# Kernel tuning notes

Measured on AMD Instinct MI355X. Metric: run time of the kernel, lower is better.

Reference implementation:

```python
import jax, jax.numpy as jnp
from jax import lax
import numpy as np

D_MODEL = 1024
BATCH = 8
SEQ = 2048
DEPTH = 2
DEC_BATCH = 128
DEC_SEQ = 8

N_META = 16
EPS = 1e-6
D_FF = 2816
N_BRANCH = 4
BRANCH_WIDTH = 256

DN_HEADS = 4
DN_DK = 64
DN_DV = 64
DN_QK = DN_HEADS * DN_DK
DN_VW = DN_HEADS * DN_DV
DN_CONV = 4
DN_CHUNK = 64

S5_WIDTH = 256
S5_GROUP = 16
S5_GROUPS = S5_WIDTH // S5_GROUP
S5_STATE = 64

LRU_WIDTH = 256
LRU_BLOCKS = 4
LRU_BLOCK = LRU_WIDTH // LRU_BLOCKS
LRU_CONV = 4
LRU_C = 8.0

CV_WIDTH = 256
CV_KERNEL = 31

IN_SIZES = (DN_QK, DN_QK, DN_VW, DN_VW, DN_HEADS, DN_HEADS, S5_WIDTH, LRU_WIDTH, LRU_WIDTH, CV_WIDTH, CV_WIDTH, N_BRANCH * D_MODEL)
N_IN = 2 * DN_QK + 2 * DN_VW + 2 * DN_HEADS + S5_WIDTH + 2 * LRU_WIDTH + 2 * CV_WIDTH + N_BRANCH * D_MODEL


def rmsnorm(x, g):
    xf = x.astype(jnp.float32)
    y = xf * lax.rsqrt(jnp.mean(xf * xf, axis=-1, keepdims=True) + EPS)
    return (y * g.astype(jnp.float32)).astype(x.dtype)


def layernorm(x, g, b):
    xf = x.astype(jnp.float32)
    xc = xf - jnp.mean(xf, axis=-1, keepdims=True)
    y = xc * lax.rsqrt(jnp.mean(xc * xc, axis=-1, keepdims=True) + EPS)
    return (y * g.astype(jnp.float32) + b.astype(jnp.float32)).astype(x.dtype)


def l2norm(x):
    return x * lax.rsqrt(jnp.sum(x * x, axis=-1, keepdims=True) + EPS)


def swiglu(x, w_gu, w_down):
    gate, up = jnp.split(x @ w_gu, 2, axis=-1)
    return (jax.nn.silu(gate) * up) @ w_down


def causal_dwconv(buf, x, w):
    k_width, ch = w.shape
    xf = jnp.concatenate([buf.astype(x.dtype), x], axis=1)
    y = lax.conv_general_dilated(xf, w[:, None, :].astype(x.dtype), window_strides=(1,), padding='VALID',
                                 dimension_numbers=('NWC', 'WIO', 'NWC'), feature_group_count=ch)
    return y, xf[:, xf.shape[1] - (k_width - 1):]


def linear_scan(a, b):
    def combine(e1, e2):
        a1, b1 = e1
        a2, b2 = e2
        return a1 * a2, a2 * b1 + b2
    return lax.associative_scan(combine, (a, b), axis=1)[1]


def to_chunks(a, n, c):
    bsz, _, h = a.shape[:3]
    a = a.reshape(bsz, n, c, h, *a.shape[3:])
    return jnp.moveaxis(jnp.moveaxis(a, 1, 0), 3, 2)


def gated_delta_rule(q, k, v, g, beta, s0):
    bsz, t, h, dk = q.shape
    dv = v.shape[-1]
    c = min(DN_CHUNK, t)
    pad = (-t) % c
    n = (t + pad) // c

    def lpad(a):
        return jnp.pad(a, [(0, 0), (pad, 0)] + [(0, 0)] * (a.ndim - 2))

    qc = to_chunks(lpad(q * dk ** -0.5), n, c)
    kc = to_chunks(lpad(k), n, c)
    vc = to_chunks(lpad(v), n, c)
    bc = to_chunks(lpad(beta), n, c)
    gc = jnp.cumsum(to_chunks(lpad(g), n, c), axis=-1)
    causal = jnp.tril(jnp.ones((c, c), bool))
    strict = jnp.tril(jnp.ones((c, c), bool), -1)
    diff = gc[..., :, None] - gc[..., None, :]
    decay = jnp.where(causal, jnp.exp(jnp.where(causal, diff, 0.0)), 0.0)
    kb = kc * bc[..., None]
    lower = jnp.where(strict, jnp.einsum('nbhid,nbhjd->nbhij', kb, kc) * decay, 0.0)
    rhs = jnp.concatenate([vc * bc[..., None], kb * jnp.exp(gc)[..., None]], axis=-1)
    sol = lax.linalg.triangular_solve(lower + jnp.eye(c, dtype=q.dtype), rhs, left_side=True, lower=True)
    u_c, w_c = sol[..., :dv], sol[..., dv:]
    intra = jnp.where(causal, jnp.einsum('nbhid,nbhjd->nbhij', qc, kc) * decay, 0.0)

    def step(s, inp):
        qi, ki, ui, wi, ai, gi = inp
        v_new = ui - jnp.einsum('bhck,bhkv->bhcv', wi, s)
        o = (jnp.einsum('bhck,bhkv->bhcv', qi * jnp.exp(gi)[..., None], s)
             + jnp.einsum('bhij,bhjv->bhiv', ai, v_new))
        g_last = gi[..., -1]
        k_dec = ki * jnp.exp(g_last[..., None] - gi)[..., None]
        s = s * jnp.exp(g_last)[..., None, None] + jnp.einsum('bhck,bhcv->bhkv', k_dec, v_new)
        return s, o

    s_fin, o = lax.scan(step, s0, (qc, kc, u_c, w_c, intra, gc))
    o = jnp.moveaxis(jnp.moveaxis(o, 2, 3), 0, 1).reshape(bsz, n * c, h, dv)[:, pad:]
    return o, s_fin


def delta_branch(q_in, k_in, v_in, z, b_in, a_in, conv_buf, s0, conv_w, a_log, dt_bias, norm_g):
    bsz, t, _ = q_in.shape
    f32 = jnp.float32
    qkv, new_buf = causal_dwconv(conv_buf, jnp.concatenate([q_in, k_in, v_in], axis=-1), conv_w)
    qkv = jax.nn.silu(qkv.astype(f32))
    q, k, v = jnp.split(qkv, [DN_QK, 2 * DN_QK], axis=-1)
    q = l2norm(q.reshape(bsz, t, DN_HEADS, DN_DK))
    k = l2norm(k.reshape(bsz, t, DN_HEADS, DN_DK))
    v = v.reshape(bsz, t, DN_HEADS, DN_DV)
    beta = jax.nn.sigmoid(b_in.astype(f32))
    g = -jnp.exp(a_log.astype(f32)) * jax.nn.softplus(a_in.astype(f32) + dt_bias.astype(f32))
    o, s_new = gated_delta_rule(q, k, v, g, beta, s0.astype(f32))
    o = o * lax.rsqrt(jnp.mean(o * o, axis=-1, keepdims=True) + EPS) * norm_g.astype(f32)
    o = o * jax.nn.silu(z.astype(f32).reshape(bsz, t, DN_HEADS, DN_DV))
    return o.reshape(bsz, t, DN_VW).astype(q_in.dtype), new_buf, s_new.astype(s0.dtype)


def s5_branch(u, h0_re, h0_im, lam_re, lam_im, log_step, b_re, b_im, c_re, c_im, d_skip, w_glu, b_glu):
    bsz, t, _ = u.shape
    f32 = jnp.float32
    uf = u.astype(f32).reshape(bsz, t, S5_GROUPS, S5_GROUP)
    lam_re = lam_re.astype(f32)
    lam_im = lam_im.astype(f32)
    dt = jnp.exp(log_step.astype(f32))[:, None]
    mag = jnp.exp(lam_re * dt)
    lb_re = mag * jnp.cos(lam_im * dt)
    lb_im = mag * jnp.sin(lam_im * dt)
    den = lam_re * lam_re + lam_im * lam_im
    cf_re = ((lb_re - 1.0) * lam_re + lb_im * lam_im) / den
    cf_im = (lb_im * lam_re - (lb_re - 1.0) * lam_im) / den
    bu_re = jnp.einsum('btgc,gpc->btgp', uf, b_re.astype(f32))
    bu_im = jnp.einsum('btgc,gpc->btgp', uf, b_im.astype(f32))
    x_re = cf_re * bu_re - cf_im * bu_im
    x_im = cf_re * bu_im + cf_im * bu_re
    h0r = h0_re.astype(f32)
    h0i = h0_im.astype(f32)
    x_re = x_re.at[:, 0].add(lb_re * h0r - lb_im * h0i)
    x_im = x_im.at[:, 0].add(lb_re * h0i + lb_im * h0r)
    a_re = jnp.broadcast_to(lb_re, x_re.shape)
    a_im = jnp.broadcast_to(lb_im, x_im.shape)

    def combine(e1, e2):
        a1r, a1i, b1r, b1i = e1
        a2r, a2i, b2r, b2i = e2
        return (a1r * a2r - a1i * a2i, a1r * a2i + a1i * a2r,
                a2r * b1r - a2i * b1i + b2r, a2r * b1i + a2i * b1r + b2i)

    _, _, h_re, h_im = lax.associative_scan(combine, (a_re, a_im, x_re, x_im), axis=1)
    y = (jnp.einsum('btgp,gcp->btgc', h_re, c_re.astype(f32)) - jnp.einsum('btgp,gcp->btgc', h_im, c_im.astype(f32))
         + d_skip.astype(f32).reshape(S5_GROUPS, S5_GROUP) * uf)
    y = jax.nn.gelu(y.reshape(bsz, t, S5_WIDTH))
    ga, gb = jnp.split(y @ w_glu.astype(f32) + b_glu.astype(f32), 2, axis=-1)
    out = ga * jax.nn.sigmoid(gb)
    return out.astype(u.dtype), h_re[:, -1].astype(h0_re.dtype), h_im[:, -1].astype(h0_im.dtype)


def lru_branch(x_in, gate_in, conv_buf, h0, conv_w, conv_b, w_a, b_a, w_x, b_x, lam):
    bsz, t, _ = x_in.shape
    f32 = jnp.float32
    xc, new_buf = causal_dwconv(conv_buf, x_in, conv_w)
    xf = xc.astype(f32) + conv_b.astype(f32)
    xb = xf.reshape(bsz, t, LRU_BLOCKS, LRU_BLOCK)
    r = jax.nn.sigmoid(jnp.einsum('btnc,ncd->btnd', xb, w_a.astype(f32)).reshape(bsz, t, LRU_WIDTH) + b_a.astype(f32))
    i = jax.nn.sigmoid(jnp.einsum('btnc,ncd->btnd', xb, w_x.astype(f32)).reshape(bsz, t, LRU_WIDTH) + b_x.astype(f32))
    log_a = -LRU_C * r * jax.nn.softplus(-lam.astype(f32))
    a = jnp.exp(log_a)
    b = jnp.sqrt(-jnp.expm1(2.0 * log_a)) * (i * xf)
    b = b.at[:, 0].add(a[:, 0] * h0.astype(f32))
    h = linear_scan(a, b)
    out = h * jax.nn.gelu(gate_in.astype(f32))
    return out.astype(x_in.dtype), new_buf, h[:, -1].astype(h0.dtype)


def conv_branch(val, gate, conv_buf, conv_w, conv_b, ln_g, ln_b):
    glu = val * jax.nn.sigmoid(gate)
    y, new_buf = causal_dwconv(conv_buf, glu, conv_w)
    y = layernorm(y + conv_b.astype(y.dtype), ln_g, ln_b)
    return jax.nn.silu(y), new_buf


def decoder_layer(x, st, p):
    s_dn, s_dnc, s_re, s_im, s_lru, s_lruc, s_cv = st
    x = x + 0.5 * swiglu(rmsnorm(x, p['ffn1_norm']), p['ffn1_w_gu'], p['ffn1_w_down'])
    u = rmsnorm(x, p['mix_norm'])
    z = u @ p['w_in']
    dq, dk, dv, dz, db, da, su, lx, lg, cval, cgate, zg = jnp.split(z, np.cumsum(IN_SIZES)[:-1].tolist(), axis=-1)
    oa, n_dnc, n_dn = delta_branch(dq, dk, dv, dz, db, da, s_dnc, s_dn, p['dn_conv_w'], p['dn_a_log'],
                                   p['dn_dt_bias'], p['dn_norm'])
    ob, n_re, n_im = s5_branch(su, s_re, s_im, p['s5_lam_re'], p['s5_lam_im'], p['s5_log_step'], p['s5_b_re'],
                               p['s5_b_im'], p['s5_c_re'], p['s5_c_im'], p['s5_d'], p['s5_w_glu'], p['s5_b_glu'])
    oc, n_lruc, n_lru = lru_branch(lx, lg, s_lruc, s_lru, p['lru_conv_w'], p['lru_conv_b'], p['lru_w_a'],
                                   p['lru_b_a'], p['lru_w_x'], p['lru_b_x'], p['lru_lam'])
    od, n_cv = conv_branch(cval, cgate, s_cv, p['cv_conv_w'], p['cv_conv_b'], p['cv_ln_g'], p['cv_ln_b'])
    branches = jnp.stack([oa, ob, oc, od], axis=-2)
    proj = jnp.einsum('btnc,ncd->btnd', branches, p['w_branch'])
    gates = jax.nn.sigmoid(zg.reshape(*zg.shape[:-1], N_BRANCH, D_MODEL))
    x = x + jnp.sum(gates * proj, axis=-2) @ p['w_out']
    x = x + 0.5 * swiglu(rmsnorm(x, p['ffn2_norm']), p['ffn2_w_gu'], p['ffn2_w_down'])
    return x, (n_dn, n_dnc, n_re, n_im, n_lru, n_lruc, n_cv)
# ... rest of the reference not shown
```

## Files before the change

### kernel.hip

```cpp
#include <hip/hip_runtime.h>
#include <hip/hip_bf16.h>
#include <hip/hip_cooperative_groups.h>
#include <cstdio>
namespace cg = cooperative_groups;

typedef unsigned short u16;
using bf16x8 = __attribute__((ext_vector_type(8))) short;
using f32x4 = __attribute__((ext_vector_type(4))) float;
using u32x4 = __attribute__((ext_vector_type(4))) unsigned int;
#define DEV __device__ __forceinline__

struct P { const float* in[46]; float* out; char* ws; };

constexpr int NTOK = 17536, TP = 2064, NPR = 16512, ZW = 2304, MT = 137;
constexpr size_t OFF_X = 65536;
constexpr size_t OFF_W = OFF_X + (size_t)NTOK * 1024 * 4;
constexpr size_t W_GU1 = 0, W_DN1 = 5767168, W_INM = 8650752, W_ING = 11010048, W_BR = 15204352, W_OUT = 16252928,
                 W_GLU = 17301504, W_GU2 = 17432576, W_DN2 = 23199744, W_END = 26083328;
constexpr size_t OFF_XN = OFF_W + W_END * 2;
constexpr size_t OFF_BA = OFF_XN + (size_t)NTOK * 1024 * 2;
constexpr size_t OFF_D = OFF_BA + (size_t)NTOK * 8 * 4;
constexpr size_t D_H = 0, D_ZM = 0, D_M = 0, D_BR = 80805888, D_LA = 116719616, D_LB = 125698048, D_Y5 = 134676480;
constexpr size_t WS_NEED = OFF_D + 143654912;
constexpr size_t OFF_GAMMA = 1024;
// ... 336 lines not shown
    for (int np = 0; np < 4; ++np) {
      const int col = (nt * 2 + wn) * 64 + np * 16 + (lane & 15);
#pragma unroll
      for (int j = 0; j < 4; ++j) {
        const int row = mt * 128 + wm * 64 + mi * 16 + (lane >> 4) * 4 + j;
        out[(size_t)row * 2816 + col] = f2bf(siluf_(acc[mi][2 * np][j]) * acc[mi][2 * np + 1][j]);
      }
    }
}
DEV void zm_tile256(const u16* A, const u16* Wt, int mt, int nt, u16* Zm, u16* sA, u16* sB) {
  f32x4 acc[4][8];
#pragma unroll
  for (int i = 0; i < 4; ++i)
#pragma unroll
    for (int j = 0; j < 8; ++j) acc[i][j] = (f32x4){0.f, 0.f, 0.f, 0.f};
  gemm_acc256(A + (size_t)mt * 128 * 1024, 1024, Wt + (size_t)nt * 256 * 1024, 1024, 1024, acc, sA, sB);
  const int tid0 = tid_(); const int lane = tid0 & 63, w = tid0 >> 6, wm = w >> 1, wn = w & 1;
#pragma unroll
  for (int mi = 0; mi < 4; ++mi)
#pragma unroll
    for (int ni = 0; ni < 8; ++ni) {
      const int col = nt * 256 + wn * 128 + ni * 16 + (lane & 15);
#pragma unroll
      for (int j = 0; j < 4; ++j) {
        const int row = mt * 128 + wm * 64 + mi * 16 + (lane >> 4) * 4 + j;
        Zm[(size_t)row * ZW + col] = f2bf(acc[mi][ni][j]);
      }
    }
}
DEV void g4_tile(const P& p, int mt, int nt, u16* sA, u16* sB) {
  const u16* BR = (const u16*)(p.ws + OFF_D + D_BR);
  const u16* XN = (const u16*)(p.ws + OFF_XN);
  const u16* Wb = (const u16*)(p.ws + OFF_W) + W_BR;
  const u16* Wg = (const u16*)(p.ws + OFF_W) + W_ING;
  u16* M = (u16*)(p.ws + OFF_D + D_M);
  f32x4 accM[4][2];
#pragma unroll
  for (int i = 0; i < 4; ++i)
#pragma unroll
    for (int j = 0; j < 2; ++j) accM[i][j] = (f32x4){0.f, 0.f, 0.f, 0.f};
#pragma unroll 1
  for (int n = 0; n < 4; ++n) {
    unsigned gate[4][2][2];
    {
      f32x4 accG[4][2];
#pragma unroll
      for (int i = 0; i < 4; ++i)
#pragma unroll
        for (int j = 0; j < 2; ++j) accG[i][j] = (f32x4){0.f, 0.f, 0.f, 0.f};
      gemm_acc<64>(XN + (size_t)mt * 128 * 1024, 1024, Wg + ((size_t)n * 1024 + nt * 64) * 1024, 1024, 1024, accG, sA, sB);
#pragma unroll
      for (int i = 0; i < 4; ++i)
#pragma unroll
        for (int j = 0; j < 2; ++j) {
          gate[i][j][0] = pack2(sigm(accG[i][j][0]), sigm(accG[i][j][1]));
          gate[i][j][1] = pack2(sigm(accG[i][j][2]), sigm(accG[i][j][3]));
        }
    }
    f32x4 accP[4][2];
#pragma unroll
    for (int i = 0; i < 4; ++i)
#pragma unroll
      for (int j = 0; j < 2; ++j) accP[i][j] = (f32x4){0.f, 0.f, 0.f, 0.f};
    gemm_acc<64>(BR + (size_t)mt * 128 * 1024 + n * 256, 1024, Wb + ((size_t)n * 1024 + nt * 64) * 256, 256, 256, accP, sA, sB);
#pragma unroll
    for (int i = 0; i < 4; ++i)
#pragma unroll
      for (int j = 0; j < 2; ++j) {
        accM[i][j][0] += bflo(gate[i][j][0]) * accP[i][j][0];
        accM[i][j][1] += bfhi(gate[i][j][0]) * accP[i][j][1];
        accM[i][j][2] += bflo(gate[i][j][1]) * accP[i][j][2];
        accM[i][j][3] += bfhi(gate[i][j][1]) * accP[i][j][3];
      }
  }
  const int tid0 = tid_(); const int lane = tid0 & 63, w = tid0 >> 6, wm = w >> 1, wn = w & 1;
#pragma unroll
  for (int mi = 0; mi < 4; ++mi)
#pragma unroll
    for (int ni = 0; ni < 2; ++ni) {
      const int col = nt * 64 + wn * 32 + ni * 16 + (lane & 15);
#pragma unroll
      for (int j = 0; j < 4; ++j) {
        const int row = mt * 128 + wm * 64 + mi * 16 + (lane >> 4) * 4 + j;
        M[(size_t)row * 1024 + col] = f2bf(accM[mi][ni][j]);
      }
    }
}

DEV void dn_conv16(const u16* __restrict__ Zm, const float* __restrict__ buf, const float* __restrict__ cw, int rowbase, int t, int c,
                   float (&o)[16]) {
#pragma unroll
  for (int e = 0; e < 16; ++e) o[e] = 0.f;
#pragma unroll
  for (int tap = 0; tap < 4; ++tap) {
    const int tau = t - 3 + tap;
    float x[16];
    if (tau >= 0) {
      const uint4* z = (const uint4*)(Zm + (size_t)(rowbase + tau) * ZW + c);
      unpack16(z[0], z[1], x);
    } else if (buf) {
      const float4* bb = (const float4*)(buf + (3 + tau) * 768 + c);
#pragma unroll
      for (int q = 0; q < 4; ++q) { float4 f = bb[q]; x[q * 4] = f.x; x[q * 4 + 1] = f.y; x[q * 4 + 2] = f.z; x[q * 4 + 3] = f.w; }
    } else {
#pragma unroll
      for (int e = 0; e < 16; ++e) x[e] = 0.f;
    }
    const float4* w4 = (const float4*)(cw + tap * 768 + c);
#pragma unroll
    for (int q = 0; q < 4; ++q) {
      float4 f = w4[q];
      o[q * 4] += f.x * x[q * 4]; o[q * 4 + 1] += f.y * x[q * 4 + 1]; o[q * 4 + 2] += f.z * x[q * 4 + 2]; o[q * 4 + 3] += f.w * x[q * 4 + 3];
    }
  }
#pragma unroll
  for (int e = 0; e < 16; ++e) o[e] = siluf_(o[e]);
}

DEV void delta_pre(const P& p, int l, int idx, float* smem) {
  float* sq = smem;
  float* sk = smem + 64 * 68;
  float* sL = smem + 2 * 64 * 68;
  float* sbeta = sL + 4096;
  float* sg = sbeta + 64;
  float* sgc = sg + 64;
  int s, h, j, pad, T;
  if (idx < 1056) { s = idx / 132; int r = idx - s * 132; h = r / 33; j = r - h * 33; pad = 48; T = TP; }
  else { int r = idx - 1056; s = 8 + (r >> 2); h = r & 3; j = 0; pad = 56; T = 8; }
  const int tid = tid_();
  const u16* Zm = (const u16*)(p.ws + OFF_D + D_ZM);
  const float* BA = (const float*)(p.ws + OFF_BA);
  const float* cw = p.in[15] + l * 4 * 768;
  const float* buf = (s >= 8) ? p.in[3] + (size_t)(l * 128 + (s - 8)) * 3 * 768 : nullptr;
  const int rowbase = rowbase_of(s);
  u16* wsb = (u16*)p.out + (size_t)idx * 20480;
  float* gamma = (float*)(p.ws + OFF_GAMMA);
  {
    const int i = tid >> 2, dq = (tid & 3) * 16;
    const int t = j * 64 + i - pad;
    float qv[16], kv[16];
    float sq_ = 0.f, sk_ = 0.f;
    if (t >= 0) {
      dn_conv16(Zm, buf, cw, rowbase, t, h * 64 + dq, qv);
      dn_conv16(Zm, buf, cw, rowbase, t, 256 + h * 64 + dq, kv);
#pragma unroll
      for (int e = 0; e < 16; ++e) { sq_ += qv[e] * qv[e]; sk_ += kv[e] * kv[e]; }
    } else {
#pragma unroll
      for (int e = 0; e < 16; ++e) { qv[e] = 0.f; kv[e] = 0.f; }
    }
    sq_ += __shfl_xor(sq_, 1, 64); sq_ += __shfl_xor(sq_, 2, 64);
    sk_ += __shfl_xor(sk_, 1, 64); sk_ += __shfl_xor(sk_, 2, 64);
    const float qs = rsqrtf(sq_ + 1e-6f) * 0.125f, ks = rsqrtf(sk_ + 1e-6f);
#pragma unroll
    for (int e = 0; e < 16; ++e) { sq[i * 68 + dq + e] = qv[e] * qs; sk[i * 68 + dq + e] = kv[e] * ks; }
  }
  if (tid < 64) {
    const int t = j * 64 + tid - pad;
    float be = 0.f, g = 0.f;
    if (t >= 0) {
      const float* ba = BA + (size_t)(rowbase + t) * 8;
      be = sigm(ba[h]);
      float a = ba[4 + h] + p.in[17][l * 4 + h];
      g = -expf(p.in[16][l * 4 + h]) * softplusf_(a);
    }
    sbeta[tid] = be;
    sg[tid] = g;
  }
  __syncthreads();
  if (tid < 64) {
    float c = 0.f;
    for (int i2 = 0; i2 <= tid; ++i2) c += sg[i2];
    sgc[tid] = c;
  }
  __syncthreads();
  {
    const int ti = tid >> 4, tj = tid & 15;
    float aL[4][4], aI[4][4];
#pragma unroll
    for (int a = 0; a < 4; ++a)
#pragma unroll
      for (int b = 0; b < 4; ++b) { aL[a][b] = 0.f; aI[a][b] = 0.f; }
    for (int d = 0; d < 64; d += 4) {
      float4 qa[4], ka[4], kb[4];
#pragma unroll
      for (int a = 0; a < 4; ++a) { qa[a] = *(const float4*)&sq[(ti + 16 * a) * 68 + d]; ka[a] = *(const float4*)&sk[(ti + 16 * a) * 68 + d]; }
#pragma unroll
      for (int b = 0; b < 4; ++b) kb[b] = *(const float4*)&sk[(tj + 16 * b) * 68 + d];
#pragma unroll
      for (int a = 0; a < 4; ++a)
#pragma unroll
        for (int b = 0; b < 4; ++b) {
          aL[a][b] += ka[a].x * kb[b].x + ka[a].y * kb[b].y + ka[a].z * kb[b].z + ka[a].w * kb[b].w;
          aI[a][b] += qa[a].x * kb[b].x + qa[a].y * kb[b].y + qa[a].z * kb[b].z + qa[a].w * kb[b].w;
        }
    }
#pragma unroll
    for (int a = 0; a < 4; ++a)
#pragma unroll
      for (int b = 0; b < 4; ++b) {
        const int i = ti + 16 * a, jj = tj + 16 * b;
        const float dec = (jj <= i) ? __expf(sgc[i] - sgc[jj]) : 0.f;
        sL[i * 64 + jj] = (jj < i) ? aL[a][b] * sbeta[i] * dec : 0.f;
        wsb[3 * 4096 + i * 64 + jj] = f2bf(aI[a][b] * dec);
      }
  }
  for (int e = tid; e < 4096; e += 256) {
    const int i = e >> 6, d = e & 63;
    wsb[2 * 4096 + e] = f2bf(sq[i * 68 + d] * __expf(sgc[i]));
  }
  for (int e = tid; e < 4096; e += 256) {
    const int d = e >> 6, i = e & 63;
    wsb[4 * 4096 + e] = f2bf(sk[i * 68 + d] * __expf(sgc[63] - sgc[i]));
  }
  if (tid == 0) gamma[idx] = __expf(sgc[63]);
  __syncthreads();
  {
    const int i = tid >> 2, dq = (tid & 3) * 16;
    const int t = j * 64 + i - pad;
    float vv[16];
    if (t >= 0) dn_conv16(Zm, buf, cw, rowbase, t, 512 + h * 64 + dq, vv);
    else {
#pragma unroll
      for (int e = 0; e < 16; ++e) vv[e] = 0.f;
    }
    const float be = sbeta[i], eg = be * __expf(sgc[i]);
#pragma unroll
    for (int e = 0; e < 16; ++e) { sq[i * 68 + dq + e] = vv[e] * be; sk[i * 68 + dq + e] *= eg; }
  }
  __syncthreads();
  {
    float* arr = (tid < 128) ? sq : sk;
    const int col = (tid >> 1) & 63, hf = tid & 1;
    for (int i = 1; i < 64; ++i) {
      float acc = 0.f;
      for (int j0 = hf * 4; j0 < i; j0 += 8) {
        const float4 l4 = *(const float4*)&sL[i * 64 + j0];
        acc -= l4.x * arr[j0 * 68 + col] + l4.y * arr[(j0 + 1) * 68 + col] + l4.z * arr[(j0 + 2) * 68 + col] + l4.w * arr[(j0 + 3) * 68 + col];
      }
      acc += __shfl_xor(acc, 1, 64);
      if (hf == 0) arr[i * 68 + col] += acc;
    }
  }
  __syncthreads();
  for (int e = tid; e < 4096; e += 256) {
    const int i = e >> 6, d = e & 63;
    wsb[e] = f2bf(sq[i * 68 + d]);
    wsb[4096 + e] = f2bf(sk[i * 68 + d]);
  }
  if (h == 0 && j == (s < 8 ? 32 : 0)) {
    float* o = st_out(p, O_PDCONV, O_SDCONV, l, s, 3 * 768);
    for (int e = tid; e < 3 * 768; e += 256) {
      const int r = e / 768, c = e - r * 768;
      o[e] = bf2f(Zm[(size_t)(rowbase + T - 3 + r) * ZW + c]);
    }
  }
}

DEV void mm64(const float* __restrict__ A, const float* __restrict__ B, float (&acc)[4][4], int ti, int tj) {
#pragma unroll 4
  for (int kk = 0; kk < 64; kk += 4) {
    float4 a[4], b[4];
#pragma unroll
    for (int x = 0; x < 4; ++x) a[x] = *(const float4*)&A[(ti + 16 * x) * 68 + kk];
#pragma unroll
    for (int y = 0; y < 4; ++y) b[y] = *(const float4*)&B[(kk + y) * 64 + tj * 4];
#pragma unroll
    for (int x = 0; x < 4; ++x) {
      acc[x][0] += a[x].x * b[0].x + a[x].y * b[1].x + a[x].z * b[2].x + a[x].w * b[3].x;
      acc[x][1] += a[x].x * b[0].y + a[x].y * b[1].y + a[x].z * b[2].y + a[x].w * b[3].y;
      acc[x][2] += a[x].x * b[0].z + a[x].y * b[1].z + a[x].z * b[2].z + a[x].w * b[3].z;
      acc[x][3] += a[x].x * b[0].w + a[x].y * b[1].w + a[x].z * b[2].w + a[x].w * b[3].w;
    }
  }
}
DEV void storeA16(float* sA, uint4 r0, uint4 r1) {
  const int tid = tid_();
  float x[16];
  unpack16(r0, r1, x);
  float* d = sA + (tid >> 2) * 68 + (tid & 3) * 16;
#pragma unroll
  for (int q = 0; q < 4; ++q) *(float4*)(d + q * 4) = make_float4(x[q * 4], x[q * 4 + 1], x[q * 4 + 2], x[q * 4 + 3]);
}

DEV void delta_seq(const P& p, int l, int s, int h, float* smem) {
  float* sS = smem;
  float* sV = smem + 4096;
  float* sA = smem + 8192;
  const int tid = tid_(), ti = tid >> 4, tj = tid & 15;
  const int n = (s < 8) ? 33 : 1, pad = (s < 8) ? 48 : 56;
  const int item0 = (s < 8) ? (s * 4 + h) * 33 : 1056 + (s - 8) * 4 + h;
  const int rowbase = rowbase_of(s);
  const float* s0 = (s >= 8) ? p.in[2] + (size_t)((l * 128 + (s - 8)) * 4 + h) * 4096 : nullptr;
  for (int e = tid; e < 4096; e += 256) sS[e] = s0 ? s0[e] : 0.f;
  const u16* wsb = (const u16*)p.out + (size_t)item0 * 20480;
  const float* gamma = (const float*)(p.ws + OFF_GAMMA) + item0;
  const u16* Zm = (const u16*)(p.ws + OFF_D + D_ZM);
  u16* BR = (u16*)(p.ws + OFF_D + D_BR);
  const float4 ng = *(const float4*)(p.in[18] + l * 64 + tj * 4);
  uint4 r0, r1;
  { const uint4* src = (const uint4*)(wsb + 4096 + tid * 16); r0 = src[0]; r1 = src[1]; }
  for (int j = 0; j < n; ++j) {
    const u16* it = wsb + (size_t)j * 20480;
    __syncthreads();
    storeA16(sA, r0, r1);
    __syncthreads();
    { const uint4* src = (const uint4*)(it + 2 * 4096 + tid * 16); r0 = src[0]; r1 = src[1]; }
    float acc[4][4];
#pragma unroll
    for (int a = 0; a < 4; ++a)
#pragma unroll
      for (int c = 0; c < 4; ++c) acc[a][c] = 0.f;
    mm64(sA, sS, acc, ti, tj);
#pragma unroll
    for (int a = 0; a < 4; ++a) {
      const int i = ti + 16 * a;
      uint2 uu = *(const uint2*)(it + i * 64 + tj * 4);
      *(float4*)&sV[i * 64 + tj * 4] = make_float4(bflo(uu.x) - acc[a][0], bfhi(uu.x) - acc[a][1], bflo(uu.y) - acc[a][2], bfhi(uu.y) - acc[a][3]);
    }
    __syncthreads();
    storeA16(sA, r0, r1);
    __syncthreads();
    { const uint4* src = (const uint4*)(it + 3 * 4096 + tid * 16); r0 = src[0]; r1 = src[1]; }
    float o[4][4];
#pragma unroll
    for (int a = 0; a < 4; ++a)
#pragma unroll
      for (int c = 0; c < 4; ++c) o[a][c] = 0.f;
    mm64(sA, sS, o, ti, tj);
    __syncthreads();
    storeA16(sA, r0, r1);
    __syncthreads();
    { const uint4* src = (const uint4*)(it + 4 * 4096 + tid * 16); r0 = src[0]; r1 = src[1]; }
    mm64(sA, sV, o, ti, tj);
#pragma unroll
    for (int a = 0; a < 4; ++a) {
      const int i = ti + 16 * a;
      const int t = j * 64 + i - pad;
      float ss = o[a][0] * o[a][0] + o[a][1] * o[a][1] + o[a][2] * o[a][2] + o[a][3] * o[a][3];
      ss += __shfl_xor(ss, 1, 64); ss += __shfl_xor(ss, 2, 64); ss += __shfl_xor(ss, 4, 64); ss += __shfl_xor(ss, 8, 64);
      if (t >= 0) {
        const float inv = rsqrtf(ss * (1.f / 64.f) + 1e-6f);
        const size_t row = (size_t)(rowbase + t);
        uint2 zz = *(const uint2*)(Zm + row * ZW + 768 + h * 64 + tj * 4);
        float y0 = o[a][0] * inv * ng.x * siluf_(bflo(zz.x));
        float y1 = o[a][1] * inv * ng.y * siluf_(bfhi(zz.x));
        float y2 = o[a][2] * inv * ng.z * siluf_(bflo(zz.y));
        float y3 = o[a][3] * inv * ng.w * siluf_(bfhi(zz.y));
        uint2 ov; ov.x = pack2(y0, y1); ov.y = pack2(y2, y3);
        *(uint2*)(BR + row * 1024 + h * 64 + tj * 4) = ov;
      }
    }
    __syncthreads();
    storeA16(sA, r0, r1);
    __syncthreads();
    if (j + 1 < n) { const uint4* src = (const uint4*)(it + 20480 + 4096 + tid * 16); r0 = src[0]; r1 = src[1]; }
#pragma unroll
    for (int a = 0; a < 4; ++a)
#pragma unroll
      for (int c = 0; c < 4; ++c) acc[a][c] = 0.f;
    mm64(sA, sV, acc, ti, tj);
    const float gm = gamma[j];
#pragma unroll
    for (int a = 0; a < 4; ++a) {
      float4* sp = (float4*)&sS[(ti + 16 * a) * 64 + tj * 4];
      float4 old = *sp;
      *sp = make_float4(gm * old.x + acc[a][0], gm * old.y + acc[a][1], gm * old.z + acc[a][2], gm * old.w + acc[a][3]);
    }
  }
  __syncthreads();
  float* so = st_out(p, O_PDELTA, O_SDELTA, l, s, 4 * 4096) + h * 4096;
  for (int e = tid; e < 4096; e += 256) so[e] = sS[e];
}

DEV void s5_block(const P& p, int l, int s, int gq, float* smem) {
  const int tid = tid_(), lane = tid & 63;
  const int w = __builtin_amdgcn_readfirstlane(tid >> 6);
  const int g = gq * 4 + w;
  float* sC = smem + w * 3248;
  float* sH = sC + 2080;
  float* sU = sH + 1040;
  const int T = (s < 8) ? TP : 8;
  const int rowbase = rowbase_of(s);
  const u16* Zm = (const u16*)(p.ws + OFF_D + D_ZM);
  u16* Y5 = (u16*)(p.ws + OFF_D + D_Y5);
  const int lg_ = l * 16 + g;
  const float lr = p.in[19][lg_ * 64 + lane], li = p.in[20][lg_ * 64 + lane];
  const float dt = expf(p.in[21][lg_]);
  const float mag = expf(lr * dt);
  const float lbr = mag * cosf(li * dt), lbi = mag * sinf(li * dt);
  const float den = lr * lr + li * li;
  const float cfr = ((lbr - 1.f) * lr + lbi * li) / den, cfi = (lbi * lr - (lbr - 1.f) * li) / den;
  float xr_c[16], xi_c[16];
  {
    const float4* br4 = (const float4*)(p.in[22] + ((size_t)lg_ * 64 + lane) * 16);
    const float4* bi4 = (const float4*)(p.in[23] + ((size_t)lg_ * 64 + lane) * 16);
#pragma unroll
    for (int q = 0; q < 4; ++q) {
      float4 a = br4[q], b = bi4[q];
      xr_c[q * 4] = cfr * a.x - cfi * b.x; xi_c[q * 4] = cfr * b.x + cfi * a.x;
      xr_c[q * 4 + 1] = cfr * a.y - cfi * b.y; xi_c[q * 4 + 1] = cfr * b.y + cfi * a.y;
      xr_c[q * 4 + 2] = cfr * a.z - cfi * b.z; xi_c[q * 4 + 2] = cfr * b.z + cfi * a.z;
      xr_c[q * 4 + 3] = cfr * a.w - cfi * b.w; xi_c[q * 4 + 3] = cfr * b.w + cfi * a.w;
    }
  }
  for (int e = lane; e < 1024; e += 64) {
    const int c = e >> 6, pp = e & 63;
    sC[(c * 65 + pp) * 2] = p.in[24][(size_t)lg_ * 1024 + e];
    sC[(c * 65 + pp) * 2 + 1] = p.in[25][(size_t)lg_ * 1024 + e];
  }
  float hr = 0.f, hi = 0.f;
  if (s >= 8) {
    hr = p.in[4][((size_t)(l * 128 + (s - 8)) * 16 + g) * 64 + lane];
    hi = p.in[5][((size_t)(l * 128 + (s - 8)) * 16 + g) * 64 + lane];
  }
  const int ytt = lane >> 3, cp = (lane & 7) * 2;
  const float d0 = p.in[26][l * 256 + g * 16 + cp], d1 = p.in[26][l * 256 + g * 16 + cp + 1];
  const u16* ubase = Zm + (size_t)rowbase * ZW + 1024 + g * 16 + (size_t)(lane >> 1) * ZW + (lane & 1) * 8;
  uint4 pu = make_uint4(0u, 0u, 0u, 0u);
  if (lane < 16) pu = *(const uint4*)(ubase);
  if (lane < 16) {
    float* d = sU + (lane >> 1) * 16 + (lane & 1) * 8;
    *(float4*)(d) = make_float4(bflo(pu.x), bfhi(pu.x), bflo(pu.y), bfhi(pu.y));
    *(float4*)(d + 4) = make_float4(bflo(pu.z), bfhi(pu.z), bflo(pu.w), bfhi(pu.w));
  }
  for (int t0 = 0; t0 < T; t0 += 8) {
    __syncthreads();
    if (lane < 16 && t0 + 8 < T) pu = *(const uint4*)(ubase + (size_t)(t0 + 8) * ZW);
#pragma unroll 2
    for (int tt = 0; tt < 8; ++tt) {
      const float4 u0 = *(const float4*)(sU + tt * 16), u1 = *(const float4*)(sU + tt * 16 + 4), u2 = *(const float4*)(sU + tt * 16 + 8),
                   u3 = *(const float4*)(sU + tt * 16 + 12);
      const float u[16] = {u0.x, u0.y, u0.z, u0.w, u1.x, u1.y, u1.z, u1.w, u2.x, u2.y, u2.z, u2.w, u3.x, u3.y, u3.z, u3.w};
      float xr = 0.f, xi = 0.f;
#pragma unroll
      for (int c = 0; c < 16; ++c) { xr += xr_c[c] * u[c]; xi += xi_c[c] * u[c]; }
      const float nr = lbr * hr - lbi * hi + xr;
      const float ni = lbr * hi + lbi * hr + xi;
      hr = nr; hi = ni;
      *(float2*)&sH[(tt * 65 + lane) * 2] = make_float2(hr, hi);
    }
    __syncthreads();
    float y0 = 0.f, y1 = 0.f;
#pragma unroll 8
    for (int pp = 0; pp < 64; ++pp) {
      const float2 hv = *(const float2*)&sH[(ytt * 65 + pp) * 2];
      const float2 c0 = *(const float2*)&sC[(cp * 65 + pp) * 2];
      const float2 c1 = *(const float2*)&sC[((cp + 1) * 65 + pp) * 2];
      y0 += hv.x * c0.x - hv.y * c0.y;
      y1 += hv.x * c1.x - hv.y * c1.y;
    }
    const size_t row = (size_t)(rowbase + t0 + ytt);
    const float2 uy = *(const float2*)(sU + ytt * 16 + cp);
    y0 = geluf_(y0 + d0 * uy.x);
    y1 = geluf_(y1 + d1 * uy.y);
    *(unsigned*)(Y5 + row * 256 + g * 16 + cp) = pack2(y0, y1);
    if (lane < 16 && t0 + 8 < T) {
      float* d = sU + (lane >> 1) * 16 + (lane & 1) * 8;
      *(float4*)(d) = make_float4(bflo(pu.x), bfhi(pu.x), bflo(pu.y), bfhi(pu.y));
      *(float4*)(d + 4) = make_float4(bflo(pu.z), bfhi(pu.z), bflo(pu.w), bfhi(pu.w));
    }
  }
  st_out(p, O_PS5RE, O_SS5RE, l, s, 1024)[g * 64 + lane] = hr;
  st_out(p, O_PS5IM, O_SS5IM, l, s, 1024)[g * 64 + lane] = hi;
}


DEV void s5_prompt(const P& p, int l, int s, int g, float* smem) {
  const int tid = tid_(), lane = tid & 63;
  const int w = __builtin_amdgcn_readfirstlane(tid >> 6);
  float* sC = smem;
  float* sE = smem + 2080;
  float* sH = smem + 2080 + 512 + w * 1168;
  float* sU = sH + 1040;
  const int rowbase = rowbase_of(s);
  const int tbeg = w * 512, tend = (w == 3) ? TP : tbeg + 512;
  const u16* Zm = (const u16*)(p.ws + OFF_D + D_ZM);
  u16* Y5 = (u16*)(p.ws + OFF_D + D_Y5);
  const int lg_ = l * 16 + g;
  const float lr = p.in[19][lg_ * 64 + lane], li = p.in[20][lg_ * 64 + lane];
  const float dt = expf(p.in[21][lg_]);
  const float mag = expf(lr * dt);
  const float lbr = mag * cosf(li * dt), lbi = mag * sinf(li * dt);
  const float den = lr * lr + li * li;
  const float cfr = ((lbr - 1.f) * lr + lbi * li) / den, cfi = (lbi * lr - (lbr - 1.f) * li) / den;
  float xr_c[16], xi_c[16];
  {
    const float4* br4 = (const float4*)(p.in[22] + ((size_t)lg_ * 64 + lane) * 16);
    const float4* bi4 = (const float4*)(p.in[23] + ((size_t)lg_ * 64 + lane) * 16);
#pragma unroll
    for (int q = 0; q < 4; ++q) {
      float4 a = br4[q], b = bi4[q];
      xr_c[q * 4] = cfr * a.x - cfi * b.x; xi_c[q * 4] = cfr * b.x + cfi * a.x;
      xr_c[q * 4 + 1] = cfr * a.y - cfi * b.y; xi_c[q * 4 + 1] = cfr * b.y + cfi * a.y;
      xr_c[q * 4 + 2] = cfr * a.z - cfi * b.z; xi_c[q * 4 + 2] = cfr * b.z + cfi * a.z;
      xr_c[q * 4 + 3] = cfr * a.w - cfi * b.w; xi_c[q * 4 + 3] = cfr * b.w + cfi * a.w;
    }
  }
  for (int e = tid; e < 1024; e += 256) {
    const int c = e >> 6, pp = e & 63;
    sC[(c * 65 + pp) * 2] = p.in[24][(size_t)lg_ * 1024 + e];
    sC[(c * 65 + pp) * 2 + 1] = p.in[25][(size_t)lg_ * 1024 + e];
  }
  const u16* ubase = Zm + (size_t)rowbase * ZW + 1024 + g * 16 + (size_t)(lane >> 1) * ZW + (lane & 1) * 8;
  float hr = 0.f, hi = 0.f;
  if (w < 3) {
    uint4 pu = make_uint4(0u, 0u, 0u, 0u);
    if (lane < 16) pu = *(const uint4*)(ubase + (size_t)tbeg * ZW);
    for (int t0 = tbeg; t0 < tend; t0 += 8) {
      if (lane < 16) {
        float* d = sU + (lane >> 1) * 16 + (lane & 1) * 8;
        *(float4*)(d) = make_float4(bflo(pu.x), bfhi(pu.x), bflo(pu.y), bfhi(pu.y));
        *(float4*)(d + 4) = make_float4(bflo(pu.z), bfhi(pu.z), bflo(pu.w), bfhi(pu.w));
      }
      if (lane < 16 && t0 + 8 < tend) pu = *(const uint4*)(ubase + (size_t)(t0 + 8) * ZW);
      __builtin_amdgcn_wave_barrier();
#pragma unroll 2
      for (int tt = 0; tt < 8; ++tt) {
        const float4 u0 = *(const float4*)(sU + tt * 16), u1 = *(const float4*)(sU + tt * 16 + 4), u2 = *(const float4*)(sU + tt * 16 + 8),
                     u3 = *(const float4*)(sU + tt * 16 + 12);
        const float u[16] = {u0.x, u0.y, u0.z, u0.w, u1.x, u1.y, u1.z, u1.w, u2.x, u2.y, u2.z, u2.w, u3.x, u3.y, u3.z, u3.w};
        float xr = 0.f, xi = 0.f;
#pragma unroll
        for (int c = 0; c < 16; ++c) { xr += xr_c[c] * u[c]; xi += xi_c[c] * u[c]; }
        const float nr = lbr * hr - lbi * hi + xr;
        const float ni = lbr * hi + lbi * hr + xi;
        hr = nr; hi = ni;
      }
      __builtin_amdgcn_wave_barrier();
    }
    *(float2*)&sE[(w * 64 + lane) * 2] = make_float2(hr, hi);
  }
  __syncthreads();
  {
    const float m512 = expf(lr * dt * 512.f);
    const float pr = m512 * cosf(li * dt * 512.f), pi = m512 * sinf(li * dt * 512.f);
    float Hr = 0.f, Hi = 0.f;
    for (int k = 0; k < w; ++k) {
      const float2 e = *(const float2*)&sE[(k * 64 + lane) * 2];
      const float nr = pr * Hr - pi * Hi + e.x, ni = pr * Hi + pi * Hr + e.y;
      Hr = nr; Hi = ni;
    }
    hr = Hr; hi = Hi;
  }
  const int ytt = lane >> 3, cp = (lane & 7) * 2;
  const float d0 = p.in[26][l * 256 + g * 16 + cp], d1 = p.in[26][l * 256 + g * 16 + cp + 1];
  {
    uint4 pu = make_uint4(0u, 0u, 0u, 0u);
    if (lane < 16) pu = *(const uint4*)(ubase + (size_t)tbeg * ZW);
    for (int t0 = tbeg; t0 < tend; t0 += 8) {
      if (lane < 16) {
        float* d = sU + (lane >> 1) * 16 + (lane & 1) * 8;
        *(float4*)(d) = make_float4(bflo(pu.x), bfhi(pu.x), bflo(pu.y), bfhi(pu.y));
        *(float4*)(d + 4) = make_float4(bflo(pu.z), bfhi(pu.z), bflo(pu.w), bfhi(pu.w));
      }
      if (lane < 16 && t0 + 8 < tend) pu = *(const uint4*)(ubase + (size_t)(t0 + 8) * ZW);
      __builtin_amdgcn_wave_barrier();
#pragma unroll 2
      for (int tt = 0; tt < 8; ++tt) {
        const float4 u0 = *(const float4*)(sU + tt * 16), u1 = *(const float4*)(sU + tt * 16 + 4), u2 = *(const float4*)(sU + tt * 16 + 8),
                     u3 = *(const float4*)(sU + tt * 16 + 12);
        const float u[16] = {u0.x, u0.y, u0.z, u0.w, u1.x, u1.y, u1.z, u1.w, u2.x, u2.y, u2.z, u2.w, u3.x, u3.y, u3.z, u3.w};
        float xr = 0.f, xi = 0.f;
#pragma unroll
        for (int c = 0; c < 16; ++c) { xr += xr_c[c] * u[c]; xi += xi_c[c] * u[c]; }
        const float nr = lbr * hr - lbi * hi + xr;
        const float ni = lbr * hi + lbi * hr + xi;
        hr = nr; hi = ni;
        *(float2*)&sH[(tt * 65 + lane) * 2] = make_float2(hr, hi);
      }
      __builtin_amdgcn_wave_barrier();
      float y0 = 0.f, y1 = 0.f;
#pragma unroll 8
      for (int pp = 0; pp < 64; ++pp) {
        const float2 hv = *(const float2*)&sH[(ytt * 65 + pp) * 2];
        const float2 c0 = *(const float2*)&sC[(cp * 65 + pp) * 2];
        const float2 c1 = *(const float2*)&sC[((cp + 1) * 65 + pp) * 2];
        y0 += hv.x * c0.x - hv.y * c0.y;
        y1 += hv.x * c1.x - hv.y * c1.y;
      }
      const size_t row = (size_t)(rowbase + t0 + ytt);
      const float2 uy = *(const float2*)(sU + ytt * 16 + cp);
      y0 = geluf_(y0 + d0 * uy.x);
      y1 = geluf_(y1 + d1 * uy.y);
      *(unsigned*)(Y5 + row * 256 + g * 16 + cp) = pack2(y0, y1);
      __builtin_amdgcn_wave_barrier();
    }
  }
  if (w == 3) {
    st_out(p, O_PS5RE, O_SS5RE, l, s, 1024)[g * 64 + lane] = hr;
    st_out(p, O_PS5IM, O_SS5IM, l, s, 1024)[g * 64 + lane] = hi;
  }
}

DEV float lru_xin(const P& p, const u16* Zm, int l, int s, int rowbase, int tau, int c) {
  if (tau >= 0) return bf2f(Zm[(size_t)(rowbase + tau) * ZW + 1280 + c]);
  if (s >= 8) return p.in[7][((size_t)(l * 128 + (s - 8)) * 3 + (3 + tau)) * 256 + c];
  return 0.f;
}
DEV void lru_pass1(const P& p, int l, int s, int t0, float* smem) {
  float* sX = smem;
  const int c = tid_();
  const int T = (s < 8) ? TP : 8;
  const int nT = min(32, T - t0);
  const int rowbase = rowbase_of(s);
  const u16* Zm = (const u16*)(p.ws + OFF_D + D_ZM);
  u16* LA = (u16*)(p.ws + OFF_D + D_LA);
  u16* LB = (u16*)(p.ws + OFF_D + D_LB);
  const float w0 = p.in[29][(l * 4 + 0) * 256 + c], w1 = p.in[29][(l * 4 + 1) * 256 + c], w2 = p.in[29][(l * 4 + 2) * 256 + c],
              w3 = p.in[29][(l * 4 + 3) * 256 + c];
  const float cb = p.in[30][l * 256 + c];
  float xm3 = lru_xin(p, Zm, l, s, rowbase, t0 - 3, c), xm2 = lru_xin(p, Zm, l, s, rowbase, t0 - 2, c),
        xm1 = lru_xin(p, Zm, l, s, rowbase, t0 - 1, c);
  u16 xin[32];
#pragma unroll
  for (int tt = 0; tt < 32; ++tt) xin[tt] = (tt < nT) ? Zm[(size_t)(rowbase + t0 + tt) * ZW + 1280 + c] : (u16)0;
#pragma unroll
  for (int tt = 0; tt < 32; ++tt) {
    const float x0 = bf2f(xin[tt]);
    sX[tt * 256 + c] = (tt < nT) ? (w0 * xm3 + w1 * xm2 + w2 * xm1 + w3 * x0 + cb) : 0.f;
    xm3 = xm2; xm2 = xm1; xm1 = x0;
  }
  __syncthreads();
  const int blk = __builtin_amdgcn_readfirstlane(c >> 6), d = c & 63;
  const float* wa = p.in[31] + (size_t)(l * 4 + blk) * 4096;
  const float* wx = p.in[33] + (size_t)(l * 4 + blk) * 4096;
  const float ba = p.in[32][l * 256 + c], bx = p.in[34][l * 256 + c];
  const float sp = softplusf_(-p.in[35][l * 256 + c]);
  for (int b8 = 0; b8 * 8 < nT; ++b8) {
    float ra[8], ia[8];
#pragma unroll
    for (int tt = 0; tt < 8; ++tt) { ra[tt] = 0.f; ia[tt] = 0.f; }
#pragma unroll 4
    for (int k = 0; k < 64; ++k) {
      const float wav = wa[k * 64 + d], wxv = wx[k * 64 + d];
#pragma unroll
      for (int tt = 0; tt < 8; ++tt) {
        const float xv = sX[(b8 * 8 + tt) * 256 + blk * 64 + k];
        ra[tt] += xv * wav; ia[tt] += xv * wxv;
      }
    }
#pragma unroll
    for (int tt = 0; tt < 8; ++tt) {
      const int t = b8 * 8 + tt;
      if (t < nT) {
        const float r = sigm(ra[tt] + ba), ig = sigm(ia[tt] + bx);
        const float la = -8.f * r * sp;
        const float bb = sqrtf(-expm1f(2.f * la)) * (ig * sX[t * 256 + c]);
        const size_t row = (size_t)(rowbase + t0 + t);
        LA[row * 256 + c] = f2bf(la);
        LB[row * 256 + c] = f2bf(bb);
      }
    }
  }
  if (t0 + nT == T) {
    float* o = st_out(p, O_PLRUC, O_SLRUC, l, s, 3 * 256);
#pragma unroll
    for (int r = 0; r < 3; ++r) o[r * 256 + c] = lru_xin(p, Zm, l, s, rowbase, T - 3 + r, c);
  }
}
DEV void lru_pass2(const P& p, int l, int s) {
  const int c = tid_();
  const int T = (s < 8) ? TP : 8;
  const int rowbase = rowbase_of(s);
  const u16* Zm = (const u16*)(p.ws + OFF_D + D_ZM);
  const u16* LA = (const u16*)(p.ws + OFF_D + D_LA);
  const u16* LB = (const u16*)(p.ws + OFF_D + D_LB);
  u16* BR = (u16*)(p.ws + OFF_D + D_BR);
  float h = (s >= 8) ? p.in[6][(size_t)(l * 128 + (s - 8)) * 256 + c] : 0.f;
  u16 na[8], nb[8], ng[8];
#pragma unroll
  for (int tt = 0; tt < 8; ++tt) {
    const size_t row = (size_t)(rowbase + tt);
    na[tt] = LA[row * 256 + c]; nb[tt] = LB[row * 256 + c]; ng[tt] = Zm[row * ZW + 1536 + c];
  }
  for (int t0 = 0; t0 < T; t0 += 8) {
    float la[8], lb[8], lg[8];
#pragma unroll
    for (int tt = 0; tt < 8; ++tt) { la[tt] = bf2f(na[tt]); lb[tt] = bf2f(nb[tt]); lg[tt] = bf2f(ng[tt]); }
    if (t0 + 8 < T) {
#pragma unroll
      for (int tt = 0; tt < 8; ++tt) {
        const size_t row = (size_t)(rowbase + t0 + 8 + tt);
        na[tt] = LA[row * 256 + c]; nb[tt] = LB[row * 256 + c]; ng[tt] = Zm[row * ZW + 1536 + c];
      }
    }
#pragma unroll
    for (int tt = 0; tt < 8; ++tt) {
      h = __expf(la[tt]) * h + lb[tt];
      BR[(size_t)(rowbase + t0 + tt) * 1024 + 512 + c] = f2bf(h * geluf_(lg[tt]));
    }
  }
  st_out(p, O_PLRU, O_SLRU, l, s, 256)[c] = h;
}

DEV void conv_item(const P& p, int l, int s, int t0, float* smem) {
  float* sG = smem;
  const int c = tid_(), lane = c & 63, w = c >> 6;
  const int T = (s < 8) ? TP : 8;
  const int nT = min(32, T - t0);
  const int rowbase = rowbase_of(s);
  const u16* Zm = (const u16*)(p.ws + OFF_D + D_ZM);
  u16* BR = (u16*)(p.ws + OFF_D + D_BR);
#pragma unroll 8
  for (int rr = 0; rr < 30 + nT; ++rr) {
    const int tau = t0 - 30 + rr;
    float gl = 0.f;
    if (tau >= 0) {
      const size_t row = (size_t)(rowbase + tau);
      gl = bf2f(Zm[row * ZW + 1792 + c]) * sigm(bf2f(Zm[row * ZW + 2048 + c]));
    } else if (s >= 8) gl = p.in[8][((size_t)(l * 128 + (s - 8)) * 30 + (30 + tau)) * 256 + c];
    sG[rr * 256 + c] = gl;
  }
  if (t0 + nT == T) {
    float* o = st_out(p, O_PCONV, O_SCONV, l, s, 30 * 256);
    for (int r = 0; r < 30; ++r) o[r * 256 + c] = sG[(nT + r) * 256 + c];
  }
  float wv[31];
#pragma unroll
  for (int j = 0; j < 31; ++j) wv[j] = p.in[36][(size_t)(l * 31 + j) * 256 + c];
  const float cb = p.in[37][l * 256 + c];
  for (int tt = 0; tt < nT; ++tt) {
    float y = cb;
#pragma unroll
    for (int j = 0; j < 31; ++j) y += wv[j] * sG[(tt + j) * 256 + c];
    sG[tt * 256 + c] = y;
  }
  __syncthreads();
  const float4 lg4 = *(const float4*)(p.in[38] + l * 256 + lane * 4);
  const float4 lb4 = *(const float4*)(p.in[39] + l * 256 + lane * 4);
  for (int tt = w; tt < nT; tt += 4) {
    const float4 v = *(const float4*)&sG[tt * 256 + lane * 4];
    float s1 = v.x + v.y + v.z + v.w;
    s1 = wave_sum(s1);
    const float mean = s1 * (1.f / 256.f);
    const float a0 = v.x - mean, a1 = v.y - mean, a2 = v.z - mean, a3 = v.w - mean;
    float s2 = a0 * a0 + a1 * a1 + a2 * a2 + a3 * a3;
    s2 = wave_sum(s2);
    const float rstd = rsqrtf(s2 * (1.f / 256.f) + 1e-6f);
    uint2 ov;
    ov.x = pack2(siluf_(a0 * rstd * lg4.x + lb4.x), siluf_(a1 * rstd * lg4.y + lb4.y));
    ov.y = pack2(siluf_(a2 * rstd * lg4.z + lb4.z), siluf_(a3 * rstd * lg4.w + lb4.w));
    *(uint2*)(BR + (size_t)(rowbase + t0 + tt) * 1024 + 768 + lane * 4) = ov;
  }
}

__global__ void __launch_bounds__(256, 2) mega(P p) {
  __shared__ __attribute__((aligned(16))) float smem[16128];
  __shared__ int s_item;
  cg::grid_group grid = cg::this_grid();
  u16* sA = (u16*)smem;
  u16* sB = sA + 128 * 72;
  const u16* W = (const u16*)(p.ws + OFF_W);
  const u16* XN = (const u16*)(p.ws + OFF_XN);
  float* X = (float*)(p.ws + OFF_X);
  u16* H = (u16*)(p.ws + OFF_D + D_H);
  u16* Zm = (u16*)(p.ws + OFF_D + D_ZM);
  const u16* M = (const u16*)(p.ws + OFF_D + D_M);
  int* ctr = (int*)p.ws;
  const int G = gridDim.x, B = blockIdx.x;

  for (int l = 0; l < 2; ++l) {
    phase_norm(p, l, 0);
    phase_convw(p, l, smem);
    grid.sync();
    for (int t = B; t < MT * 22; t += G) dual_tile256(XN, W + W_GU1, t % MT, t / MT, H, sA, sB);
    grid.sync();
    for (int t = B; t < MT * 8; t += G) resid_tile(H, 2816, 2816, W + W_DN1, t % MT, t / MT, X, 0.5f, sA, sB);
    grid.sync();
    phase_norm(p, l, 1);
    grid.sync();
    for (int t = B; t < MT * 9; t += G) zm_tile256(XN, W + W_INM, t % MT, t / MT, Zm, sA, sB);
    grid.sync();
    for (;;) {
      __syncthreads();
      if (threadIdx.x == 0) s_item = atomicAdd(&ctr[l * 2], 1);
      __syncthreads();
      const int it = s_item;
      if (it >= 3504) break;
      int ll = l;
      asm volatile("" : "+s"(ll));
      if (it < 128) s5_prompt(p, ll, it >> 4, it & 15, smem);
      else if (it < 1696) delta_pre(p, ll, it - 128, smem);
      else if (it < 2216) { int i = it - 1696; conv_item(p, ll, i / 65, (i % 65) * 32, smem); }
      else if (it < 2344) conv_item(p, ll, 8 + (it - 2216), 0, smem);
      else if (it < 2864) { int i = it - 2344; lru_pass1(p, ll, i / 65, (i % 65) * 32, smem); }
      else if (it < 2992) lru_pass1(p, ll, 8 + (it - 2864), 0, smem);
      else { int i = it - 2992; s5_block(p, ll, 8 + (i >> 2), i & 3, smem); }
    }
    grid.sync();
    for (;;) {
      __syncthreads();
      if (threadIdx.x == 0) s_item = atomicAdd(&ctr[l * 2 + 1], 1);
      __syncthreads();
      const int it = s_item;
      if (it >= 1228) break;
      int ll = l;
      asm volatile("" : "+s"(ll));
      if (it < 32) delta_seq(p, ll, it >> 2, it & 3, smem);
      else if (it < 40) lru_pass2(p, ll, it - 32);
      else if (it < 588) { int i = it - 40; dual_tile<1>((const u16*)(p.ws + OFF_D + D_Y5), 256, 256, W + W_GLU, i % MT, i / MT, (u16*)(p.ws + OFF_D + D_BR), 1024, 256, p.in[28] + ll * 512, sA, sB); }
      else if (it < 1100) { int i = it - 588; delta_seq(p, ll, 8 + (i >> 2), i & 3, smem); }
      else lru_pass2(p, ll, 8 + (it - 1100));
    }
    grid.sync();
    for (int t = B; t < MT * 16; t += G) g4_tile(p, t % MT, t / MT, sA, sB);
    grid.sync();
    for (int t = B; t < MT * 8; t += G) resid_tile(M, 1024, 1024, W + W_OUT, t % MT, t / MT, X, 1.0f, sA, sB);
    grid.sync();
    phase_norm(p, l, 2);
    grid.sync();
    for (int t = B; t < MT * 22; t += G) dual_tile256(XN, W + W_GU2, t % MT, t / MT, H, sA, sB);
    grid.sync();
    for (int t = B; t < MT * 8; t += G) resid_tile(H, 2816, 2816, W + W_DN2, t % MT, t / MT, X, 0.5f, sA, sB);
    grid.sync();
  }
  phase_norm(p, 0, 3);
}

extern "C" void kernel_launch(void* const* d_in, const int* in_sizes, int n_in, void* d_out, int out_size, void* d_ws,
                              size_t ws_size, hipStream_t stream) {
  P p{};
  for (int i = 0; i < 46; ++i) p.in[i] = (const float*)d_in[i];
  p.out = (float*)d_out;
  p.ws = (char*)d_ws;
  static int grid_blocks = 0;
  if (!grid_blocks) {
    int dev = 0, cus = 0, per = 0;
    hipGetDevice(&dev);
    hipDeviceGetAttribute(&cus, hipDeviceAttributeMultiprocessorCount, dev);
    hipOccupancyMaxActiveBlocksPerMultiprocessor(&per, mega, 256, 0);
    if (per > 2) per = 2;
    if (per < 1) per = 1;
    grid_blocks = cus * per;
  }
  if (ws_size < WS_NEED) fprintf(stderr, "workspace too small: %zu < %zu\n", ws_size, (size_t)WS_NEED);
  hipMemsetAsync(d_ws, 0, 256, stream);
  void* args[] = {&p};
  hipError_t e = hipLaunchCooperativeKernel((void*)mega, dim3(grid_blocks), dim3(256), args, 0, stream);
  if (e != hipSuccess) fprintf(stderr, "cooperative launch failed: %s (grid %d)\n", hipGetErrorString(e), grid_blocks);
}
```

Before: 6.945 ms.

## Split prompt RG-LRU scan across waves and prefetch delta_seq operands

Result: faster. 6.760 ms (-2.7%).

```diff
diff --git a/kernel.hip b/kernel.hip
--- a/kernel.hip
+++ b/kernel.hip
@@ -662,6 +662,15 @@
   { const uint4* src = (const uint4*)(wsb + 4096 + tid * 16); r0 = src[0]; r1 = src[1]; }
   for (int j = 0; j < n; ++j) {
     const u16* it = wsb + (size_t)j * 20480;
+    uint2 uu_pf[4], zz_pf[4];
+#pragma unroll
+    for (int a = 0; a < 4; ++a) {
+      const int i = ti + 16 * a;
+      uu_pf[a] = *(const uint2*)(it + i * 64 + tj * 4);
+      const int t = j * 64 + i - pad;
+      zz_pf[a] = (t >= 0) ? *(const uint2*)(Zm + (size_t)(rowbase + t) * ZW + 768 + h * 64 + tj * 4) : make_uint2(0u, 0u);
+    }
+    const float gm = gamma[j];
     __syncthreads();
     storeA16(sA, r0, r1);
     __syncthreads();
@@ -675,7 +684,7 @@
 #pragma unroll
     for (int a = 0; a < 4; ++a) {
       const int i = ti + 16 * a;
-      uint2 uu = *(const uint2*)(it + i * 64 + tj * 4);
+      const uint2 uu = uu_pf[a];
       *(float4*)&sV[i * 64 + tj * 4] = make_float4(bflo(uu.x) - acc[a][0], bfhi(uu.x) - acc[a][1], bflo(uu.y) - acc[a][2], bfhi(uu.y) - acc[a][3]);
     }
     __syncthreads();
@@ -702,7 +711,7 @@
       if (t >= 0) {
         const float inv = rsqrtf(ss * (1.f / 64.f) + 1e-6f);
         const size_t row = (size_t)(rowbase + t);
-        uint2 zz = *(const uint2*)(Zm + row * ZW + 768 + h * 64 + tj * 4);
+        const uint2 zz = zz_pf[a];
         float y0 = o[a][0] * inv * ng.x * siluf_(bflo(zz.x));
         float y1 = o[a][1] * inv * ng.y * siluf_(bfhi(zz.x));
         float y2 = o[a][2] * inv * ng.z * siluf_(bflo(zz.y));
@@ -720,7 +729,6 @@
 #pragma unroll
       for (int c = 0; c < 4; ++c) acc[a][c] = 0.f;
     mm64(sA, sV, acc, ti, tj);
-    const float gm = gamma[j];
 #pragma unroll
     for (int a = 0; a < 4; ++a) {
       float4* sp = (float4*)&sS[(ti + 16 * a) * 64 + tj * 4];
@@ -1052,6 +1060,59 @@
     }
   }
   st_out(p, O_PLRU, O_SLRU, l, s, 256)[c] = h;
+}
+
+
+DEV void lru_prompt(const P& p, int l, int s, int cg, float* smem) {
+  const int tid = tid_(), lane = tid & 63;
+  const int w = __builtin_amdgcn_readfirstlane(tid >> 6);
+  const int c = cg * 64 + lane;
+  float* sE = smem;
+  float* sL = smem + 256;
+  const int rowbase = rowbase_of(s);
+  const int tbeg = w * 512, tend = (w == 3) ? TP : tbeg + 512;
+  const u16* Zm = (const u16*)(p.ws + OFF_D + D_ZM);
+  const u16* LA = (const u16*)(p.ws + OFF_D + D_LA);
+  const u16* LB = (const u16*)(p.ws + OFF_D + D_LB);
+  u16* BR = (u16*)(p.ws + OFF_D + D_BR);
+  {
+    float h = 0.f, sl = 0.f;
+    for (int t0 = tbeg; t0 < tend; t0 += 8) {
+      u16 na[8], nb[8];
+#pragma unroll
+      for (int tt = 0; tt < 8; ++tt) { const size_t row = (size_t)(rowbase + t0 + tt); na[tt] = LA[row * 256 + c]; nb[tt] = LB[row * 256 + c]; }
+#pragma unroll
+      for (int tt = 0; tt < 8; ++tt) { const float la = bf2f(na[tt]); h = __expf(la) * h + bf2f(nb[tt]); sl += la; }
+    }
+    sE[w * 64 + lane] = h; sL[w * 64 + lane] = sl;
+  }
+  __syncthreads();
+  float h = 0.f;
+  for (int k = 0; k < w; ++k) h = __expf(sL[k * 64 + lane]) * h + sE[k * 64 + lane];
+  u16 na[8], nb[8], ng[8];
+#pragma unroll
+  for (int tt = 0; tt < 8; ++tt) {
+    const size_t row = (size_t)(rowbase + tbeg + tt);
+    na[tt] = LA[row * 256 + c]; nb[tt] = LB[row * 256 + c]; ng[tt] = Zm[row * ZW + 1536 + c];
+  }
+  for (int t0 = tbeg; t0 < tend; t0 += 8) {
+    float la[8], lb[8], lg[8];
+#pragma unroll
+    for (int tt = 0; tt < 8; ++tt) { la[tt] = bf2f(na[tt]); lb[tt] = bf2f(nb[tt]); lg[tt] = bf2f(ng[tt]); }
+    if (t0 + 8 < tend) {
+#pragma unroll
+      for (int tt = 0; tt < 8; ++tt) {
+        const size_t row = (size_t)(rowbase + t0 + 8 + tt);
+        na[tt] = LA[row * 256 + c]; nb[tt] = LB[row * 256 + c]; ng[tt] = Zm[row * ZW + 1536 + c];
+      }
+    }
+#pragma unroll
+    for (int tt = 0; tt < 8; ++tt) {
+      h = __expf(la[tt]) * h + lb[tt];
+      BR[(size_t)(rowbase + t0 + tt) * 1024 + 512 + c] = f2bf(h * geluf_(lg[tt]));
+    }
+  }
+  if (w == 3) st_out(p, O_PLRU, O_SLRU, l, s, 256)[c] = h;
 }
 
 DEV void conv_item(const P& p, int l, int s, int t0, float* smem) {
@@ -1154,14 +1215,14 @@
       if (threadIdx.x == 0) s_item = atomicAdd(&ctr[l * 2 + 1], 1);
       __syncthreads();
       const int it = s_item;
-      if (it >= 1228) break;
+      if (it >= 1252) break;
       int ll = l;
       asm volatile("" : "+s"(ll));
       if (it < 32) delta_seq(p, ll, it >> 2, it & 3, smem);
-      else if (it < 40) lru_pass2(p, ll, it - 32);
-      else if (it < 588) { int i = it - 40; dual_tile<1>((const u16*)(p.ws + OFF_D + D_Y5), 256, 256, W + W_GLU, i % MT, i / MT, (u16*)(p.ws + OFF_D + D_BR), 1024, 256, p.in[28] + ll * 512, sA, sB); }
-      else if (it < 1100) { int i = it - 588; delta_seq(p, ll, 8 + (i >> 2), i & 3, smem); }
-      else lru_pass2(p, ll, 8 + (it - 1100));
+      else if (it < 64) { int i = it - 32; lru_prompt(p, ll, i >> 2, i & 3, smem); }
+      else if (it < 612) { int i = it - 64; dual_tile<1>((const u16*)(p.ws + OFF_D + D_Y5), 256, 256, W + W_GLU, i % MT, i / MT, (u16*)(p.ws + OFF_D + D_BR), 1024, 256, p.in[28] + ll * 512, sA, sB); }
+      else if (it < 1124) { int i = it - 612; delta_seq(p, ll, 8 + (i >> 2), i & 3, smem); }
+      else lru_pass2(p, ll, 8 + (it - 1124));
     }
     grid.sync();
     for (int t = B; t < MT * 16; t += G) g4_tile(p, t % MT, t / MT, sA, sB);
```
